# Performance work log

Hardware: AMD Instinct MI355X
Metric: run time of the kernel (lower is better)

## Reference

```python
import jax
import jax.numpy as jnp
from jax import lax

D_MODEL = 2048
BATCH = 32
SEQ = 256
DEPTH = 4
DEC_BATCH = 2
DEC_SEQ = 4096
PAST_LEN = 512

GRID_W = 64
N_MIXERS = 3
N_WIN = (DEPTH + 2) // 3
N_MLA = (DEPTH + 1) // 3
N_GLA = DEPTH // 3
Q_BLOCK = 128
EPS = 1e-6
ROPE_BASE = 10000.0
NEG = -1e30
WIN_HEADS = 16
WIN_KV_HEADS = 4
WIN_GROUP = WIN_HEADS // WIN_KV_HEADS
WIN_HEAD_DIM = D_MODEL // WIN_HEADS
WINDOW = 128
MLA_HEADS = 16
MLA_Q_RANK = 512
MLA_KV_RANK = 256
MLA_NOPE = 128
MLA_ROPE = 64
MLA_V = 128
MLA_SCALE = (MLA_NOPE + MLA_ROPE) ** -0.5
GLA_HEADS = 4
GLA_DK = D_MODEL // 2 // GLA_HEADS
GLA_DV = D_MODEL // GLA_HEADS
GLA_GATE_RANK = 16
GLA_TAU = 16.0
GLA_CHUNK = 64
FFN_HIDDEN = 4 * D_MODEL


def rmsnorm(x, g):
    xf = x.astype(jnp.float32)
    y = xf * lax.rsqrt(jnp.mean(xf * xf, axis=-1, keepdims=True) + EPS)
    return (y * g.astype(jnp.float32)).astype(x.dtype)


def modulation(cond, w, b):
    m = jax.nn.silu(cond) @ w + b
    return jnp.split(m[..., None, :], 6, axis=-1)


def modulate(x, g, shift, scale):
    return rmsnorm(x, g) * (1 + scale) + shift


def grid_positions(n_tokens):
    rows = n_tokens // GRID_W
    row = jnp.repeat(jnp.arange(rows, dtype=jnp.int32), GRID_W)
    col = jnp.tile(jnp.arange(GRID_W, dtype=jnp.int32), rows)
    return row, col


def rope_1d(x, pos):
    half = x.shape[-1] // 2
    inv_freq = ROPE_BASE ** (-jnp.arange(half, dtype=jnp.float32) / half)
    ang = pos.astype(jnp.float32)[:, None] * inv_freq[None, :]
    cos = jnp.cos(ang)[None, :, None, :]
    sin = jnp.sin(ang)[None, :, None, :]
    xf = x.astype(jnp.float32)
    x1, x2 = xf[..., :half], xf[..., half:]
    return jnp.concatenate([x1 * cos - x2 * sin, x2 * cos + x1 * sin], axis=-1).astype(x.dtype)


def axial_rope(x):
    row, col = grid_positions(x.shape[1])
    r = x.shape[-1] // 2
    return jnp.concatenate([rope_1d(x[..., :r], row), rope_1d(x[..., r:], col)], axis=-1)


def attn_core(q, k, v, valid, sink):
    s = jnp.einsum('bqhgd,bkhd->bhgqk', q, k, preferred_element_type=jnp.float32)
    if valid is not None:
        s = jnp.where(valid, s, NEG)
    if sink is not None:
        sk = jnp.broadcast_to(sink.astype(jnp.float32)[None, :, :, None, None], s.shape[:-1] + (1,))
        p = jax.nn.softmax(jnp.concatenate([s, sk], axis=-1), axis=-1)[..., :-1]
    else:
        p = jax.nn.softmax(s, axis=-1)
    return jnp.einsum('bhgqk,bkhe->bqhge', p.astype(v.dtype), v)


def dense_attention(q, k, v, sink):
    B, Lq = q.shape[:2]
    nb = Lq // Q_BLOCK
    qb = jnp.moveaxis(q.reshape((B, nb, Q_BLOCK) + q.shape[2:]), 1, 0)
    ob = lax.map(lambda qq: attn_core(qq, k, v, None, sink), qb)
    return jnp.moveaxis(ob, 0, 1).reshape((B, Lq) + ob.shape[3:])


def window_attention(q, k, v, k_ctx, v_ctx, sink):
    B, L = q.shape[:2]
    nb = L // Q_BLOCK
    Lc = k_ctx.shape[1]
    pad = ((0, 0), (Q_BLOCK, Q_BLOCK), (0, 0), (0, 0))
    kp, vp = jnp.pad(k, pad), jnp.pad(v, pad)
    qi = jnp.arange(Q_BLOCK)[:, None]
    kj = jnp.arange(3 * Q_BLOCK)[None, :] - Q_BLOCK
    rel_ok = jnp.abs(kj - qi) <= WINDOW
    ctx_ok = jnp.ones((Q_BLOCK, Lc), dtype=bool)

    def one_block(n):
        start = n * Q_BLOCK
        qq = lax.dynamic_slice_in_dim(q, start, Q_BLOCK, axis=1)
        kk = lax.dynamic_slice_in_dim(kp, start, 3 * Q_BLOCK, axis=1)
        vv = lax.dynamic_slice_in_dim(vp, start, 3 * Q_BLOCK, axis=1)
        key_pos = start + kj
        valid = rel_ok & (key_pos >= 0) & (key_pos < L)
        valid = jnp.concatenate([ctx_ok, valid], axis=1)
        return attn_core(qq, jnp.concatenate([k_ctx, kk], axis=1),
                         jnp.concatenate([v_ctx, vv], axis=1), valid, sink)

    ob = lax.map(one_block, jnp.arange(nb))
    return jnp.moveaxis(ob, 0, 1).reshape((B, L) + ob.shape[3:])


def win_qkv(h, w_qkv):
    B, L, _ = h.shape
    qkv = h @ w_qkv
    nq = WIN_HEADS * WIN_HEAD_DIM
    nkv = WIN_KV_HEADS * WIN_HEAD_DIM
    q = qkv[..., :nq].reshape(B, L, WIN_HEADS, WIN_HEAD_DIM)
    k = qkv[..., nq:nq + nkv].reshape(B, L, WIN_KV_HEADS, WIN_HEAD_DIM)
    v = qkv[..., nq + nkv:].reshape(B, L, WIN_KV_HEADS, WIN_HEAD_DIM)
    return q, k, v


def win_group(q):
    B, L = q.shape[:2]
    return (q * WIN_HEAD_DIM ** -0.5).reshape(B, L, WIN_KV_HEADS, WIN_GROUP, WIN_HEAD_DIM)


def win_context(h, w_qkv, sink, w_o):
    B, L, _ = h.shape
    q, k, v = win_qkv(h, w_qkv)
    o = dense_attention(win_group(q), k, v, sink.reshape(WIN_KV_HEADS, WIN_GROUP))
    return o.reshape(B, L, -1) @ w_o, k, v


def win_latent(h, k_ctx, v_ctx, w_qkv, sink, w_o):
    B, L, _ = h.shape
    q, k, v = win_qkv(h, w_qkv)
    q, k = axial_rope(q), axial_rope(k)
    o = window_attention(win_group(q), k, v, k_ctx, v_ctx, sink.reshape(WIN_KV_HEADS, WIN_GROUP))
    return o.reshape(B, L, -1) @ w_o


def mla_down(h, w_down, q_norm, kv_norm, w_uq):
    B, L, _ = h.shape
    d = h @ w_down
    cq = rmsnorm(d[..., :MLA_Q_RANK], q_norm)
    ckv = rmsnorm(d[..., MLA_Q_RANK:MLA_Q_RANK + MLA_KV_RANK], kv_norm)
    k_rope = d[..., MLA_Q_RANK + MLA_KV_RANK:]
    q = (cq @ w_uq).reshape(B, L, MLA_HEADS, MLA_NOPE + MLA_ROPE)
    return q, ckv, k_rope


def mla_expand(ckv, k_rope, w_ukv):
    B, L, _ = ckv.shape
    kv = (ckv @ w_ukv).reshape(B, L, MLA_HEADS, MLA_NOPE + MLA_V)
    k = jnp.concatenate([kv[..., :MLA_NOPE],
                         jnp.broadcast_to(k_rope[:, :, None, :], (B, L, MLA_HEADS, MLA_ROPE))], axis=-1)
    return k, kv[..., MLA_NOPE:]


def mla_attend(q, k, v, w_o):
    B, L = q.shape[:2]
    o = dense_attention((q * MLA_SCALE)[:, :, :, None, :], k, v, None)
    return o.reshape(B, L, -1) @ w_o


def mla_context(h, w_down, q_norm, w_uq, kv_norm, w_ukv, w_o):
    q, ckv, k_rope = mla_down(h, w_down, q_norm, kv_norm, w_uq)
    k, v = mla_expand(ckv, k_rope, w_ukv)
    return mla_attend(q, k, v, w_o), ckv, k_rope


def mla_latent(h, ckv_ctx, krope_ctx, w_down, q_norm, w_uq, kv_norm, w_ukv, w_o):
    q, ckv, k_rope = mla_down(h, w_down, q_norm, kv_norm, w_uq)
    q = jnp.concatenate([q[..., :MLA_NOPE], axial_rope(q[..., MLA_NOPE:])], axis=-1)
    k_rope = axial_rope(k_rope[:, :, None, :])[:, :, 0, :]
    k_c, v_c = mla_expand(ckv_ctx, krope_ctx, w_ukv)
    k_l, v_l = mla_expand(ckv, k_rope, w_ukv)
    return mla_attend(q, jnp.concatenate([k_c, k_l], axis=1), jnp.concatenate([v_c, v_l], axis=1), w_o)


def gla_log_gate(h, wa1, wa2, ba):
    z = (h @ wa1) @ wa2 + ba
    return jax.nn.log_sigmoid(z.astype(jnp.float32)) / GLA_TAU


def gla_chunk_scan(q, k, v, g, s0):
    B, H, L, _ = q.shape
    n = L // GLA_CHUNK

    def to_chunks(t):
        return jnp.moveaxis(t.reshape(B, H, n, GLA_CHUNK, t.shape[-1]), 2, 0)

    tri = jnp.tril(jnp.ones((GLA_CHUNK, GLA_CHUNK), dtype=bool))

    def step(s, inp):
        qc, kc, vc, gc = inp
        qc, kc, vc = qc.astype(jnp.float32), kc.astype(jnp.float32), vc.astype(jnp.float32)
        b = lax.cumsum(gc.astype(jnp.float32), axis=2)
        b_last = b[:, :, -1:, :]
        q_t = qc * jnp.exp(b)
        k_t = kc * jnp.exp(-b)
        a = jnp.where(tri, jnp.einsum('bhid,bhjd->bhij', q_t, k_t), 0.0)
        o = jnp.einsum('bhij,bhje->bhie', a, vc) + jnp.einsum('bhid,bhde->bhie', q_t, s)
        k_dec = kc * jnp.exp(b_last - b)
        s_new = jnp.exp(b_last)[:, :, 0, :, None] * s + jnp.einsum('bhjd,bhje->bhde', k_dec, vc)
        return s_new, o

    s_fin, o = lax.scan(step, s0.astype(jnp.float32), (to_chunks(q), to_chunks(k), to_chunks(v), to_chunks(g)))
    o = jnp.moveaxis(o, 0, 2).reshape(B, H, L, v.shape[-1])
    return o.astype(v.dtype), s_fin.astype(v.dtype)


def gla_mixer(h, s_f0, s_b0, w_in, wa1, wa2, ba, norm_g, w_o):
    B, L, _ = h.shape
    p = h @ w_in
    nk = GLA_HEADS * GLA_DK
    nv = GLA_HEADS * GLA_DV

    def heads(t, d):
        return t.reshape(B, L, GLA_HEADS, d).transpose(0, 2, 1, 3)

    q = heads(p[..., :nk], GLA_DK) * GLA_DK ** -0.5
    k = heads(p[..., nk:2 * nk], GLA_DK)
    v = heads(p[..., 2 * nk:2 * nk + nv], GLA_DV)
    r = p[..., 2 * nk + nv:]
    g_f = heads(gla_log_gate(h, wa1[0], wa2[0], ba[0]), GLA_DK)
    g_b = heads(gla_log_gate(h, wa1[1], wa2[1], ba[1]), GLA_DK)
    o_f, s_f = gla_chunk_scan(q, k, v, g_f, s_f0)
    flip = lambda t: jnp.flip(t, axis=2)
    o_b, s_b = gla_chunk_scan(flip(q), flip(k), flip(v), flip(g_b), s_b0)
    o = (o_f + flip(o_b)).transpose(0, 2, 1, 3)
    o = rmsnorm(o, norm_g).reshape(B, L, nv) * jax.nn.silu(r)
    return o @ w_o, s_f, s_b


def sqrelu_ffn(h, w1, w2):
    return jnp.square(jax.nn.relu(h @ w1)) @ w2


def setup_inputs(seed: int = 0) -> dict:
    key = jax.random.key(seed)
    ks = jax.random.split(key, 32)

# ... rest of the reference not shown
```

## Files before the change

kernel.hip:

```cpp
#include <hip/hip_runtime.h>
#include <cstdio>
#include <cstdint>
namespace pg8 {
#define PG8_LAS __attribute__((address_space(3)))
typedef unsigned short bf16_t;
typedef short bf16x8 __attribute__((ext_vector_type(8)));
typedef float f32x4 __attribute__((ext_vector_type(4)));
typedef unsigned u32x4 __attribute__((ext_vector_type(4)));
constexpr int BM = 256, BK = 64, HALF = 128, HTB = HALF * BK * 2  , STAGE_BYTES = 8 * HTB, NXCD = 8, WGM = 8;

__host__ __device__ __forceinline__ int lds_byte(int r, int c) { const int st = (r >> 4) * 2 + (c >> 5), rr = r & 15, cc = c & 31, ob = rr * 64 + cc * 2; return st * 1024 + (ob ^ (((ob >> 9) & 1) << 5)); }
__host__ __device__ __forceinline__ void stage_rc(int b, int& R, int& C) { const int st = b / 1024, sb = b % 1024, swz = sb ^ (((sb >> 9) & 1) << 5); R = (st >> 1) * 16 + swz / 64; C = (st & 1) * 32 + (swz % 64) / 2; }
__host__ __device__ __forceinline__ int perm32(int rho) { const int n = rho >> 4, i = rho & 15; return 8 * (i >> 2) + 4 * n + (i & 3); }

struct Unit { int pm, pn; };
struct Gemm { const bf16_t* A; const bf16_t* Bt; int M, N, K; };

struct StaticOrder {
    int nM, nN, nwg, G, c;
    __host__ __device__ void init(int M, int N, int G_, int c_) { nM = M / BM; nN = N / BM; nwg = nM * nN; G = G_; c = c_; }
    __host__ __device__ bool next(int i, Unit& u) const {
        const long L = (long)i * G + c; if (L >= nwg) return false;
        int wgid = (int)L; { const int q = nwg / NXCD, r = nwg % NXCD, xcd = wgid % NXCD, off = wgid / NXCD; wgid = (xcd < r ? xcd * (q + 1) : r * (q + 1) + (xcd - r) * q) + off; }
        const int nig = WGM * nN, gid = wgid / nig, fm = gid * WGM, gsz = (nM - fm) < WGM ? (nM - fm) : WGM;
// ... 198 lines not shown
        const unsigned old = xb_add(&bar[XB_XSUB(b.x)], 1u);
        const unsigned gen = old / nloc;
        if (old + 1u == (gen + 1u) * nloc) {
            __builtin_amdgcn_fence(__ATOMIC_RELEASE, "agent");
            asm volatile("s_waitcnt vmcnt(0)" ::: "memory");
            const unsigned og = xb_add(&bar[XB_TOP], 1u);
            const unsigned tg = og / nx;
            if (og + 1u == (tg + 1u) * nx) xb_add(&bar[XB_TOPGEN], 1u);
            else XB_SPIN(xb_ld(&bar[XB_TOPGEN]) == tg, bar);
            __builtin_amdgcn_fence(__ATOMIC_ACQUIRE, "agent");
            xb_add(&bar[XB_XGEN(b.x)], 1u);
            asm volatile("s_waitcnt vmcnt(0)" ::: "memory");
        } else {
            XB_SPIN(xb_ld(&bar[XB_XGEN(b.x)]) == gen, bar);
            __builtin_amdgcn_fence(__ATOMIC_ACQUIRE, "agent");
            asm volatile("s_waitcnt vmcnt(0)" ::: "memory");
        }
    }
    __syncthreads();
}

constexpr int NWAVES = 8;
constexpr int DM = 2048, MTOK = 16384, MP = 8192, FFH = 8192;
constexpr float EPS = 1e-6f;
constexpr size_t MiB = 1u << 20;
constexpr size_t WS_CTL = 0, CTL_ZERO_BYTES = 1 * MiB;
constexpr size_t WS_MOD = 1 * MiB;
constexpr size_t WS_TABW = 2 * MiB;
constexpr size_t WS_TABM = 2 * MiB + 65536;
constexpr size_t WS_W1T = 4 * MiB;
constexpr size_t WS_W2T = 132 * MiB;
constexpr size_t WS_WQKVT = 260 * MiB;
constexpr size_t WS_WWOT = 284 * MiB;
constexpr size_t WS_MWDT = 300 * MiB;
constexpr size_t WS_MWUQT = 304 * MiB;
constexpr size_t WS_MWUKVT = 307 * MiB;
constexpr size_t WS_MWOT = 309 * MiB;
constexpr size_t WS_GWINT = 317 * MiB;
constexpr size_t WS_GWOT = 342 * MiB;
constexpr size_t WS_CTXK = 350 * MiB;
constexpr size_t WS_CTXV = 352 * MiB;
constexpr size_t WS_X = 354 * MiB;
constexpr size_t WS_H = 482 * MiB;
constexpr size_t WS_AO = 546 * MiB;
constexpr size_t WS_SCR = 610 * MiB;
constexpr size_t WS_HID = WS_SCR;
constexpr size_t WS_WQ = WS_SCR, WS_WK = WS_SCR + 64 * MiB, WS_WV = WS_SCR + 80 * MiB;
constexpr size_t WS_MD = WS_SCR, WS_MCQ = WS_SCR + 64 * MiB, WS_MCKV = WS_SCR + 80 * MiB, WS_MKR = WS_SCR + 89 * MiB, WS_MQ = WS_SCR + 92 * MiB, WS_MKN = WS_SCR + 188 * MiB, WS_MV = WS_SCR + 256 * MiB;
constexpr size_t WS_GQ = WS_SCR, WS_GK = WS_SCR + 32 * MiB, WS_GV = WS_SCR + 64 * MiB, WS_GR = WS_SCR + 128 * MiB, WS_GU = WS_SCR + 192 * MiB,
                 WS_GQT = WS_SCR + 194 * MiB, WS_GKD = WS_SCR + 258 * MiB, WS_GAM = WS_SCR + 322 * MiB, WS_GDEC = WS_SCR + 338 * MiB, WS_GOF = WS_SCR + 340 * MiB, WS_GOB = WS_SCR + 468 * MiB;
constexpr size_t WS_END = WS_SCR + 596 * MiB;
constexpr size_t O_YP = 0, O_YS = 16777216, O_WK = 33554432, O_WV = 41943040, O_CKV = 50331648, O_KR = 52428800, O_GF = 52953088, O_GB = 69730304, O_END = 86507520;
constexpr int CW_BAR = 4096;
constexpr int RING_BYTES = 131072, MISC_OFF = RING_BYTES + 320, LDS_BYTES = 147456;

struct Args {
    const float* in[32]; float* out; unsigned char* ws; int ph_lo, ph_hi, li, pad;
};
enum { I_XP = 0, I_XS, I_C, I_CWK, I_CWV, I_CCKV, I_CKR, I_SGF, I_SGB, I_CCTX, I_ADAW, I_ADAB, I_NORMG, I_WQKV, I_SINK, I_WWO, I_MWD, I_MQN, I_MWUQ, I_MKVN, I_MWUKV, I_MWO,
       I_GWIN, I_GWA1, I_GWA2, I_GBA, I_GNORM, I_GWO, I_W1, I_W2, I_FNORM };

__device__ __forceinline__ int cond_of_pm(int pm) { return pm < 32 ? 0 : (pm >> 4) - 1; }

struct EpiResid {
    static constexpr bool PERM = true, AFTER_DRAIN = false;
    const float* xp; const float* xs; float* X; const float* gate; int first;
    __device__ __forceinline__ void operator()(const pg8::f32x4 (&acc)[2][2][4][2], const pg8::Unit& u, int wr, int wc, int fr, int fq) const {
        const int row0 = u.pm * 256 + wr * 64 + fr, col0 = u.pn * 256 + wc * 32 + 8 * fq;
        const float* gp = gate + (size_t)cond_of_pm(u.pm) * 12288 + col0;
        f32x4 gv[2][2];
#pragma unroll
        for (int bj = 0; bj < 2; ++bj)
#pragma unroll
            for (int n = 0; n < 2; ++n) gv[bj][n] = *(const f32x4*)(gp + bj * 128 + 4 * n);
#pragma unroll
        for (int ai = 0; ai < 2; ++ai)
#pragma unroll
            for (int m = 0; m < 4; ++m) {
                const int row = row0 + ai * 128 + m * 16;
                const float* sp = first ? (row < MP ? xp + (size_t)row * DM : xs + (size_t)(row - MP) * DM) : X + (size_t)row * DM;
                float* dp = X + (size_t)row * DM;
#pragma unroll
                for (int bj = 0; bj < 2; ++bj)
#pragma unroll
                    for (int n = 0; n < 2; ++n) {
                        const int c = col0 + bj * 128 + 4 * n;
                        const f32x4 xv = *(const f32x4*)(sp + c);
                        *(f32x4*)(dp + c) = xv + gv[bj][n] * acc[ai][bj][m][n];
                    }
            }
    }
};

struct EpiRelu2 {
    static constexpr bool PERM = true, AFTER_DRAIN = false;
    bf16* O; int ldc;
    __device__ __forceinline__ void operator()(const pg8::f32x4 (&acc)[2][2][4][2], const pg8::Unit& u, int wr, int wc, int fr, int fq) const {
        const int row0 = u.pm * 256 + wr * 64 + fr, col0 = u.pn * 256 + wc * 32 + 8 * fq;
#pragma unroll
        for (int ai = 0; ai < 2; ++ai)
#pragma unroll
            for (int m = 0; m < 4; ++m) {
                bf16* rp = O + (size_t)(row0 + ai * 128 + m * 16) * ldc + col0;
#pragma unroll
                for (int bj = 0; bj < 2; ++bj) {
                    f32x4 a = acc[ai][bj][m][0], b = acc[ai][bj][m][1];
                    a = __builtin_elementwise_max(a, (f32x4){0.f, 0.f, 0.f, 0.f}); b = __builtin_elementwise_max(b, (f32x4){0.f, 0.f, 0.f, 0.f});
                    a = a * a; b = b * b;
                    v4u w; w.x = cvtpk(a[0], a[1]); w.y = cvtpk(a[2], a[3]); w.z = cvtpk(b[0], b[1]); w.w = cvtpk(b[2], b[3]);
                    *(v4u*)(rp + bj * 128) = w;
// ... 91 lines not shown
    __device__ __forceinline__ void operator()(const pg8::f32x4 (&acc)[2][2][4][2], const pg8::Unit& u, int wr, int wc, int fr, int fq) const {
        const int row0 = u.pm * 256 + wr * 64 + fr, cl = u.pn * 128 + wc * 32 + 8 * fq;
#pragma unroll
        for (int ai = 0; ai < 2; ++ai)
#pragma unroll
            for (int m = 0; m < 4; ++m) {
                const size_t ro = (size_t)(row0 + ai * 128 + m * 16) * 2048 + cl;
                *(v4u*)(KN + ro) = pack8(acc[ai][0][m][0], acc[ai][0][m][1]);
                *(v4u*)(V + ro) = pack8(acc[ai][1][m][0], acc[ai][1][m][1]);
            }
    }
};

struct EpiGlaIn {
    static constexpr bool PERM = true, AFTER_DRAIN = false;
    bf16 *q, *k, *v, *r; float* uo;
    __device__ __forceinline__ void operator()(const pg8::f32x4 (&acc)[2][2][4][2], const pg8::Unit& u, int wr, int wc, int fr, int fq) const {
        const int row0 = u.pm * 256 + wr * 64 + fr, cl = wc * 32 + 8 * fq; const int pn = u.pn;
#pragma unroll
        for (int ai = 0; ai < 2; ++ai)
#pragma unroll
            for (int m = 0; m < 4; ++m) {
                const int row = row0 + ai * 128 + m * 16;
#pragma unroll
                for (int bj = 0; bj < 2; ++bj) {
                    f32x4 a = acc[ai][bj][m][0], b = acc[ai][bj][m][1];
                    const int c = pn * 256 + bj * 128 + cl;
                    if (pn < 4) { a = a * 0.0625f; b = b * 0.0625f; *(v4u*)(q + (size_t)row * 1024 + c) = pack8(a, b); }
                    else if (pn < 8) { *(v4u*)(k + (size_t)row * 1024 + (c - 1024)) = pack8(a, b); }
                    else if (pn < 16) { *(v4u*)(v + (size_t)row * 2048 + (c - 2048)) = pack8(a, b); }
                    else if (pn < 24) { *(v4u*)(r + (size_t)row * 2048 + (c - 4096)) = pack8(a, b); }
                    else if (bj == 0 && wc == 0) { float* op = uo + (size_t)row * 32 + 8 * fq; *(f32x4*)op = a; *(f32x4*)(op + 4) = b; }
                }
            }
    }
};

struct Frame {
    LAS unsigned char* lds; unsigned char* ldsg;
    int tid, lane, wave, G, bx;
    const float* const* in; float* out; unsigned char* ws;
};
#define WSP(T, off) ((T*)(F.ws + (off)))

__device__ __forceinline__ int perm_win(int p) { const int u = p >> 3, v = p & 7; return (u < 8 ? 0 : 64) + (u & 7) * 4 + (v & 3) + ((v & 4) ? 32 : 0); }
__device__ __forceinline__ int perm_mla(int p) { const int u = p >> 3, v = p & 7; return (u < 4 ? 0 : 32) + (u & 3) * 4 + (v & 3) + ((v & 4) ? 16 : 0); }
__device__ __forceinline__ int srcmap(int mode, int n) {
    if (mode == 1) { if (n >= 2560) return n; return (n & ~127) + perm_win(n & 127); }
    if (mode == 2) { if (n < 768) return n; if (n >= 832) return -1; return 768 + perm_mla(n - 768); }
    if (mode == 3) { const int hh = n / 192, p = n - hh * 192; if (p < 128) return n; return hh * 192 + 128 + perm_mla(p - 128); }
    return n;
}
__device__ __forceinline__ void tr_item(const float* W, int K, int Nsrc, int nblk, bf16* WT, int mode, LAS float* scr, int item, int lane) {
    const int kb = item / nblk, nb = item - kb * nblk, k0 = 64 * kb, n0 = 32 * nb;
    const int sc = srcmap(mode, n0 + (lane & 31));
#pragma unroll 8
    for (int i = 0; i < 32; ++i) { const int kk = 2 * i + (lane >> 5); scr[kk * 33 + (lane & 31)] = sc >= 0 ? W[(size_t)(k0 + kk) * Nsrc + sc] : 0.f; }
    LDS_WAIT(); asm volatile("" ::: "memory");
    const int c = lane & 7;
#pragma unroll
    for (int jj = 0; jj < 4; ++jj) { const int n = (lane >> 3) + 8 * jj; const LAS float* s = scr + (8 * c) * 33 + n;
        v4u o; o.x = pk2(s[0 * 33], s[1 * 33]); o.y = pk2(s[2 * 33], s[3 * 33]); o.z = pk2(s[4 * 33], s[5 * 33]); o.w = pk2(s[6 * 33], s[7 * 33]);
        *(GAS v4u*)(WT + (size_t)(n0 + n) * K + k0 + 8 * c) = o; }
    LDS_WAIT(); asm volatile("" ::: "memory");
}

__device__ __forceinline__ void p0_prologue(Frame& F) {
    const int tid = F.tid, lane = F.lane, wave = F.wave;
    for (int it = F.bx; it < 192; it += F.G) {
        const int l = it / 48, nb = it - l * 48;
        LAS float* sl = (LAS float*)F.lds; LAS float* red = sl + 3 * 2048;
        for (int e = tid; e < 3 * 2048; e += 512) { const int c = e >> 11, k = e & 2047; const float v = (c == 0) ? F.in[I_CCTX][k] : F.in[I_C][(c - 1) * 2048 + k]; sl[e] = v / (1.f + __expf(-v)); }
        __syncthreads();
        const float* Wp = F.in[I_ADAW] + ((size_t)l * 2048 + wave * 256) * 12288 + nb * 256 + lane * 4;
        f32x4 a0 = {0.f, 0.f, 0.f, 0.f}, a1 = a0, a2 = a0;
        for (int k = 0; k < 256; k += 8) {
            f32x4 w[8];
#pragma unroll
            for (int jj = 0; jj < 8; ++jj) w[jj] = *(const f32x4*)(Wp + (size_t)(k + jj) * 12288);
#pragma unroll
            for (int jj = 0; jj < 8; ++jj) { const int kk = wave * 256 + k + jj; a0 += w[jj] * sl[kk]; a1 += w[jj] * sl[2048 + kk]; a2 += w[jj] * sl[4096 + kk]; }
        }
        *(LAS f32x4*)(red + (wave * 3 + 0) * 256 + lane * 4) = a0; *(LAS f32x4*)(red + (wave * 3 + 1) * 256 + lane * 4) = a1; *(LAS f32x4*)(red + (wave * 3 + 2) * 256 + lane * 4) = a2;
        __syncthreads();
        for (int e = tid; e < 768; e += 512) { const int c = e >> 8, n = e & 255; float s = F.in[I_ADAB][l * 12288 + nb * 256 + n];
#pragma unroll
            for (int w8 = 0; w8 < 8; ++w8) s += red[(w8 * 3 + c) * 256 + n];
            WSP(float, WS_MOD)[(size_t)(l * 3 + c) * 12288 + nb * 256 + n] = s; }
        __syncthreads();
    }
    if (F.bx == F.G - 1) {
        for (int e = tid; e < 64 * 32; e += 512) { const int pos = e >> 5, i = e & 31; const float inv = exp2f(-(float)i * (13.287712379549449f / 32.f)); const float ang = (float)pos * inv;
            WSP(f32x2, WS_TABW)[e] = (f32x2){cosf(ang), sinf(ang)}; }
        for (int e = tid; e < 64 * 16; e += 512) { const int pos = e >> 4, i = e & 15; const float inv = exp2f(-(float)i * (13.287712379549449f / 16.f)); const float ang = (float)pos * inv;
            WSP(f32x2, WS_TABM)[e] = (f32x2){cosf(ang), sinf(ang)}; }
    }
    const int gt = F.bx * 512 + tid, NGT = F.G * 512;
    for (int e = gt; e < 2 * 2 * 512 * 512; e += NGT) {
        const int c = e & 511, pos = (e >> 9) & 511, b = (e >> 18) & 1, jj = e >> 19;
        const size_t sbase = (((size_t)b * 2 + jj) * 512 + pos) * 512;
        WSP(bf16, WS_CTXK)[e] = (bf16)f2bf(F.in[I_CWK][sbase + (c & ~127) + perm_win(c & 127)]);
        WSP(bf16, WS_CTXV)[e] = (bf16)f2bf(F.in[I_CWV][sbase + c]);
    }
    for (int e = gt; e < 256 * 2048; e += NGT) { const int n = e >> 11, k = e & 2047; float v = 0.f; if (n < 32) v = F.in[I_GWA1][((size_t)(n >> 4) * 2048 + k) * 16 + (n & 15)];
        WSP(bf16, WS_GWINT)[(size_t)(6144 + n) * 2048 + k] = (bf16)f2bf(v); }
    LAS float* scr = (LAS float*)(F.lds + wave * 16384);
    const int gw = F.bx * NWAVES + wave, NGW = F.G * NWAVES;
    constexpr int C_W1 = 32 * 256, C_W2 = 128 * 64, C_QKV = 32 * 96, C_WO = 32 * 64, C_MWD = 32 * 32, C_MUQ = 8 * 96, C_MUKV = 4 * 128, C_GWIN = 32 * 192;
    constexpr int NITEMS = 4 * C_W1 + 4 * C_W2 + 2 * C_QKV + 2 * C_WO + C_MWD + C_MUQ + C_MUKV + C_WO + C_GWIN + C_WO;
    for (int it = gw; it < NITEMS; it += NGW) {
        int r = it;
        if (r < 4 * C_W1) { const int l = r / C_W1; r -= l * C_W1; tr_item(F.in[I_W1] + (size_t)l * 2048 * 8192, 2048, 8192, 256, WSP(bf16, WS_W1T) + (size_t)l * 8192 * 2048, 0, scr, r, lane); continue; } r -= 4 * C_W1;
        if (r < 4 * C_W2) { const int l = r / C_W2; r -= l * C_W2; tr_item(F.in[I_W2] + (size_t)l * 8192 * 2048, 8192, 2048, 64, WSP(bf16, WS_W2T) + (size_t)l * 2048 * 8192, 0, scr, r, lane); continue; } r -= 4 * C_W2;
        if (r < 2 * C_QKV) { const int l = r / C_QKV; r -= l * C_QKV; tr_item(F.in[I_WQKV] + (size_t)l * 2048 * 3072, 2048, 3072, 96, WSP(bf16, WS_WQKVT) + (size_t)l * 3072 * 2048, 1, scr, r, lane); continue; } r -= 2 * C_QKV;
        if (r < 2 * C_WO) { const int l = r / C_WO; r -= l * C_WO; tr_item(F.in[I_WWO] + (size_t)l * 2048 * 2048, 2048, 2048, 64, WSP(bf16, WS_WWOT) + (size_t)l * 2048 * 2048, 0, scr, r, lane); continue; } r -= 2 * C_WO;
        if (r < C_MWD) { tr_item(F.in[I_MWD], 2048, 832, 32, WSP(bf16, WS_MWDT), 2, scr, r, lane); continue; } r -= C_MWD;
        if (r < C_MUQ) { tr_item(F.in[I_MWUQ], 512, 3072, 96, WSP(bf16, WS_MWUQT), 3, scr, r, lane); continue; } r -= C_MUQ;
        if (r < C_MUKV) { tr_item(F.in[I_MWUKV], 256, 4096, 128, WSP(bf16, WS_MWUKVT), 0, scr, r, lane); continue; } r -= C_MUKV;
        if (r < C_WO) { tr_item(F.in[I_MWO], 2048, 2048, 64, WSP(bf16, WS_MWOT), 0, scr, r, lane); continue; } r -= C_WO;
        if (r < C_GWIN) { tr_item(F.in[I_GWIN], 2048, 6144, 192, WSP(bf16, WS_GWINT), 0, scr, r, lane); continue; } r -= C_GWIN;
        tr_item(F.in[I_GWO], 2048, 2048, 64, WSP(bf16, WS_GWOT), 0, scr, r, lane);
    }
}

__device__ __forceinline__ const float* x_row(Frame& F, int L, int row) {
    return L == 0 ? (row < MP ? F.in[I_XP] + (size_t)row * DM : F.in[I_XS] + (size_t)(row - MP) * DM) : WSP(float, WS_X) + (size_t)row * DM;
}
__device__ __forceinline__ void mod_phase(Frame& F, int L, int which, int first) {
    const int gw = F.bx * NWAVES + F.wave, NGW = F.G * NWAVES, lane = F.lane;
    for (int rb = gw; rb < MTOK / 8; rb += NGW) {
        const int row0 = rb * 8, cond = row0 < MP ? 0 : (row0 >> 12) - 1;
        const float* mv = WSP(float, WS_MOD) + (size_t)(L * 3 + cond) * 12288 + (which ? 3 * 2048 : 0);
        const float* g = F.in[I_NORMG] + (size_t)(L * 2 + which) * 2048;
        f32x4 a[8], s[8];
#pragma unroll
        for (int jj = 0; jj < 8; ++jj) { const int col = 4 * lane + 256 * jj; const f32x4 gv = *(const f32x4*)(g + col), sc = *(const f32x4*)(mv + 2048 + col); s[jj] = *(const f32x4*)(mv + col); a[jj] = gv * (sc + 1.f); }
        for (int r = 0; r < 8; ++r) {
            const int row = row0 + r; const float* xr = x_row(F, first ? 0 : 1, row);
            f32x4 v[8]; float ss = 0.f;
#pragma unroll
            for (int jj = 0; jj < 8; ++jj) { v[jj] = *(const f32x4*)(xr + 4 * lane + 256 * jj); ss += (v[jj][0] * v[jj][0] + v[jj][1] * v[jj][1]) + (v[jj][2] * v[jj][2] + v[jj][3] * v[jj][3]); }
            const float rstd = rsqrtf(wave_sum(ss) * (1.f / 2048.f) + EPS);
            bf16* hr = WSP(bf16, WS_H) + (size_t)row * DM;
#pragma unroll
            for (int jj = 0; jj < 8; ++jj) { const f32x4 y = v[jj] * rstd * a[jj] + s[jj]; v2u w; w.x = cvtpk(y[0], y[1]); w.y = cvtpk(y[2], y[3]); *(v2u*)(hr + 4 * lane + 256 * jj) = w; }
        }
    }
}
__device__ __forceinline__ void final_phase(Frame& F) {
    const int gw = F.bx * NWAVES + F.wave, NGW = F.G * NWAVES, lane = F.lane;
    const float* g = F.in[I_FNORM];
    for (int row = gw; row < MTOK; row += NGW) {
        const float* xr = WSP(float, WS_X) + (size_t)row * DM;
        f32x4 v[8]; float ss = 0.f;
#pragma unroll
        for (int jj = 0; jj < 8; ++jj) { v[jj] = *(const f32x4*)(xr + 4 * lane + 256 * jj); ss += (v[jj][0] * v[jj][0] + v[jj][1] * v[jj][1]) + (v[jj][2] * v[jj][2] + v[jj][3] * v[jj][3]); }
        const float rstd = rsqrtf(wave_sum(ss) * (1.f / 2048.f) + EPS);
        float* orow = F.out + (size_t)row * DM;
#pragma unroll
        for (int jj = 0; jj < 8; ++jj) { const int col = 4 * lane + 256 * jj; *(f32x4*)(orow + col) = v[jj] * rstd * *(const f32x4*)(g + col); }
    }
}

namespace att {
constexpr int QBLK = 32, KVBLK = 64;
constexpr int SHM_V = 16384, SHM_K = 16384, SHM_KR = 8192;
constexpr int OFF_V = 0, OFF_K = 2 * SHM_V, OFF_KR = 2 * SHM_V + 2 * SHM_K, OFF_WS = OFF_KR + 2 * SHM_KR, OFF_QR = OFF_WS + NWAVES * 64 * 4, LDS_ATT = OFF_QR + NWAVES * 4096;
#define KSWZ(row, colB) ((row) * 256 + ((colB) ^ (((row) & 7) << 4)))
#define KRSWZ(row, chunk) ((row) * 128 + ((((chunk) ^ ((row) >> 1)) & 7) << 4))
__device__ __forceinline__ int crow(int r, int hi) { return (r & 3) + 8 * (r >> 2) + 4 * hi; }
template <int DQK> struct Cst { static constexpr float SCALE = DQK == 128 ? 0.088388347648318440f : 0.072168783648703220f; static constexpr float C = SCALE * 1.4426950408889634f; };
constexpr float THR = 8.f;

template <int DQK>
// ... 356 lines not shown
        for (int t = 0; t < 16; ++t) {
            const f32x4 dc = *(const LAS f32x4*)(L + ODEC + (16 * t + 4 * gq) * 4);
            S[t] = S[t] * dc;
#pragma unroll
            for (int ks = 0; ks < 2; ++ks) { const LAS char* kp = L + OK_ + (32 * ks + 4 * gq + (cl >> 2)) * PK + 32 * t + 8 * (cl & 3);
                const s16x4 lo = vtr(kp), hi = vtr(kp + 16 * PK); S[t] = MFMA16(CAT8(lo, hi), vb[ks], S[t]); }
        }
        __syncthreads();
        if (s + 1 < nch) { LWRITE(); }
        __syncthreads();
    }
    if (!sample) { float* so = F.out + (d == 0 ? O_GF : O_GB) + ((size_t)(seq * 4 + h) * 256) * 512 + sl * 128 + 16 * wave + cl;
#pragma unroll
        for (int t = 0; t < 16; ++t)
#pragma unroll
            for (int r = 0; r < 4; ++r) so[(size_t)(16 * t + 4 * gq + r) * 512] = S[t][r];
    }
#undef GLOAD
#undef LWRITE
}
__device__ __forceinline__ void gla_scan_phase(Frame& F) {
    const int NS = 64;
    if (F.G > 2 * NS) {
        if (F.bx < NS) { const int c = F.bx; gla_scan_item(F, 32 + (c >> 5), (c >> 3) & 3, (c >> 2) & 1, c & 3); }
        else for (int it = F.bx - NS; it < 1024; it += F.G - NS) gla_scan_item(F, it >> 5, (it >> 3) & 3, (it >> 2) & 1, it & 3);
    } else {
        for (int it = F.bx; it < 1024 + NS; it += F.G) { if (it < NS) gla_scan_item(F, 32 + (it >> 5), (it >> 3) & 3, (it >> 2) & 1, it & 3); else { const int i2 = it - NS; gla_scan_item(F, i2 >> 5, (i2 >> 3) & 3, (i2 >> 2) & 1, i2 & 3); } }
    }
}
__device__ __forceinline__ void gla_post_phase(Frame& F) {
    const int gw = F.bx * NWAVES + F.wave, NGW = F.G * NWAVES, lane = F.lane;
    const float* OFp = WSP(float, WS_GOF); const float* OBp = WSP(float, WS_GOB); const bf16* GR = WSP(bf16, WS_GR); bf16* AO = WSP(bf16, WS_AO); const float* gn = F.in[I_GNORM];
    for (int row = gw; row < MTOK; row += NGW) {
#pragma unroll
        for (int hh = 0; hh < 4; ++hh) {
            const size_t o0 = (size_t)row * 2048 + hh * 512 + 4 * lane;
            const f32x4 v0 = *(const f32x4*)(OFp + o0) + *(const f32x4*)(OBp + o0), v1 = *(const f32x4*)(OFp + o0 + 256) + *(const f32x4*)(OBp + o0 + 256);
            float ss = (v0[0] * v0[0] + v0[1] * v0[1]) + (v0[2] * v0[2] + v0[3] * v0[3]) + (v1[0] * v1[0] + v1[1] * v1[1]) + (v1[2] * v1[2] + v1[3] * v1[3]);
            const float rstd = rsqrtf(wave_sum(ss) * (1.f / 512.f) + EPS);
            const v2u r0 = *(const v2u*)(GR + o0), r1 = *(const v2u*)(GR + o0 + 256);
            f32x4 ra = {bf2f((unsigned short)(r0.x & 0xffff)), bf2f((unsigned short)(r0.x >> 16)), bf2f((unsigned short)(r0.y & 0xffff)), bf2f((unsigned short)(r0.y >> 16))};
            f32x4 rb = {bf2f((unsigned short)(r1.x & 0xffff)), bf2f((unsigned short)(r1.x >> 16)), bf2f((unsigned short)(r1.y & 0xffff)), bf2f((unsigned short)(r1.y >> 16))};
#pragma unroll
            for (int i = 0; i < 4; ++i) { ra[i] = ra[i] / (1.f + __expf(-ra[i])); rb[i] = rb[i] / (1.f + __expf(-rb[i])); }
            const f32x4 y0 = v0 * rstd * *(const f32x4*)(gn + 4 * lane) * ra, y1 = v1 * rstd * *(const f32x4*)(gn + 256 + 4 * lane) * rb;
            v2u w; w.x = cvtpk(y0[0], y0[1]); w.y = cvtpk(y0[2], y0[3]); *(v2u*)(AO + o0) = w;
            w.x = cvtpk(y1[0], y1[1]); w.y = cvtpk(y1[2], y1[3]); *(v2u*)(AO + o0 + 256) = w;
        }
    }
}

#ifndef MK_N_LAUNCHES
#define MK_N_LAUNCHES 1
#endif
constexpr int N_PHASES = 34;
__global__ void __launch_bounds__(NWAVES * 64, 2) mk_fwd(Args args) {
    extern __shared__ __attribute__((aligned(16))) unsigned char lds[];
    Frame F;
    F.lds = (LAS unsigned char*)lds; F.ldsg = lds;
    F.tid = threadIdx.x; F.lane = F.tid & 63; F.wave = __builtin_amdgcn_readfirstlane(F.tid >> 6);
    F.G = gridDim.x; F.bx = blockIdx.x;
    F.in = args.in; F.out = args.out; F.ws = args.ws;
    volatile LAS unsigned* MISC = (volatile LAS unsigned*)(F.lds + MISC_OFF);
    if (F.tid < 32) MISC[F.tid] = 0u;
    __syncthreads();
    const int lo = args.ph_lo, hi = args.ph_hi;
    const bool use_bar = (hi - lo) > 1;
    XcdBarrier bar; bar.bar = (unsigned*)(F.ws + WS_CTL) + CW_BAR + args.li * XCD_BAR_WORDS; bar.x = 0; bar.st = nullptr;
    if (use_bar) bar = xcd_barrier_post((unsigned*)(F.ws + WS_CTL) + CW_BAR + args.li * XCD_BAR_WORDS, MISC + 8);
#ifdef PH_ONLY
#define IN(k) ((k) == PH_ONLY && lo <= (k) && (k) < hi)
#else
#define IN(k) (lo <= (k) && (k) < hi)
#endif
#define SEAM(k) do { if (IN(k) && IN((k) + 1)) xcd_barrier(bar); } while (0)
    LAS unsigned char* ring = F.lds;

    if (IN(0)) { p0_prologue(F); } SEAM(0);

#define GEMM_PHASE(EpiT, epi, Aptr, Bptr, M_, N_, K_) do { pg8::Gemm g{(const pg8::bf16_t*)(Aptr), (const pg8::bf16_t*)(Bptr), (M_), (N_), (K_)}; pg8::StaticOrder S; S.init((M_), (N_), F.G, F.bx); \
        pg8::gemm_phase<EpiT, pg8::StaticOrder, true, true>(ring, g, S, epi); } while (0)

#define LAYER_TAIL(P, L, WOT) \
    if (IN((P))) { EpiResid E{F.in[I_XP], F.in[I_XS], WSP(float, WS_X), WSP(float, WS_MOD) + (size_t)((L) * 3) * 12288 + 2 * 2048, (L) == 0 ? 1 : 0}; \
        GEMM_PHASE(EpiResid, E, WSP(bf16, WS_AO), (WOT), MTOK, DM, DM); } SEAM((P)); \
    if (IN((P) + 1)) { mod_phase(F, (L), 1, 0); } SEAM((P) + 1); \
    if (IN((P) + 2)) { EpiRelu2 E{WSP(bf16, WS_HID), FFH}; GEMM_PHASE(EpiRelu2, E, WSP(bf16, WS_H), WSP(bf16, WS_W1T) + (size_t)(L) * FFH * DM, MTOK, FFH, DM); } SEAM((P) + 2); \
    if (IN((P) + 3)) { EpiResid E{F.in[I_XP], F.in[I_XS], WSP(float, WS_X), WSP(float, WS_MOD) + (size_t)((L) * 3) * 12288 + 5 * 2048, 0}; \
        GEMM_PHASE(EpiResid, E, WSP(bf16, WS_HID), WSP(bf16, WS_W2T) + (size_t)(L) * DM * FFH, MTOK, DM, FFH); } SEAM((P) + 3);

#define WIN_LAYER(P, L, J) \
    if (IN((P))) { mod_phase(F, (L), 0, (L) == 0 ? 1 : 0); } SEAM((P)); \
    if (IN((P) + 1)) { EpiQkvWin E{WSP(bf16, WS_WQ), WSP(bf16, WS_WK), WSP(bf16, WS_WV), F.out + O_WK, F.out + O_WV, (J), WSP(f32x2, WS_TABW)}; \
        GEMM_PHASE(EpiQkvWin, E, WSP(bf16, WS_H), WSP(bf16, WS_WQKVT) + (size_t)(J) * 3072 * DM, MTOK, 3072, DM); } SEAM((P) + 1); \
    if (IN((P) + 2)) { attn_win_phase(F, (J)); } SEAM((P) + 2); \
    LAYER_TAIL((P) + 3, (L), WSP(bf16, WS_WWOT) + (size_t)(J) * DM * DM)

    WIN_LAYER(1, 0, 0)
    if (IN(8)) { mod_phase(F, 1, 0, 0); } SEAM(8);
    if (IN(9)) { EpiF32 E{WSP(float, WS_MD), 1024}; GEMM_PHASE(EpiF32, E, WSP(bf16, WS_H), WSP(bf16, WS_MWDT), MTOK, 1024, DM); } SEAM(9);
    if (IN(10)) { mla_norm_phase(F); } SEAM(10);
    if (IN(11)) {
        { EpiMlaQ E{WSP(bf16, WS_MQ), WSP(f32x2, WS_TABM)}; GEMM_PHASE(EpiMlaQ, E, WSP(bf16, WS_MCQ), WSP(bf16, WS_MWUQT), MTOK, 3072, 512); }
        { EpiMlaKV E{WSP(bf16, WS_MKN), WSP(bf16, WS_MV)}; GEMM_PHASE(EpiMlaKV, E, WSP(bf16, WS_MCKV), WSP(bf16, WS_MWUKVT), MTOK + 1024, 4096, 256); }
    } SEAM(11);
    if (IN(12)) { attn_mla_phase(F); } SEAM(12);
    LAYER_TAIL(13, 1, WSP(bf16, WS_MWOT))
    if (IN(17)) { mod_phase(F, 2, 0, 0); } SEAM(17);
    if (IN(18)) { EpiGlaIn E{WSP(bf16, WS_GQ), WSP(bf16, WS_GK), WSP(bf16, WS_GV), WSP(bf16, WS_GR), WSP(float, WS_GU)}; GEMM_PHASE(EpiGlaIn, E, WSP(bf16, WS_H), WSP(bf16, WS_GWINT), MTOK, 6400, DM); } SEAM(18);
    if (IN(19)) { gla_prep_phase(F); } SEAM(19);
    if (IN(20)) { gla_scan_phase(F); } SEAM(20);
    if (IN(21)) { gla_post_phase(F); } SEAM(21);
    LAYER_TAIL(22, 2, WSP(bf16, WS_GWOT))
    WIN_LAYER(26, 3, 1)
    if (IN(33)) { final_phase(F); }
#undef IN
#undef SEAM
}

extern "C" void kernel_launch(void* const* d_in, const int* in_sizes, int n_in, void* d_out, int out_size, void* d_ws, size_t ws_size, hipStream_t stream) {
    static int grid = 0;
    if (grid == 0) {
        if (n_in != 31 || (size_t)out_size != O_END || ws_size < WS_END) { fprintf(stderr, "kernel_launch: shape mismatch n_in %d out %d ws %zu (need %zu)\n", n_in, out_size, ws_size, (size_t)WS_END); grid = -1; return; }
        int dev = 0, cus = 0, per_cu = 0;
        if (hipGetDevice(&dev) != hipSuccess || hipDeviceGetAttribute(&cus, hipDeviceAttributeMultiprocessorCount, dev) != hipSuccess) { grid = -1; return; }
        if (hipFuncSetAttribute((const void*)mk_fwd, hipFuncAttributeMaxDynamicSharedMemorySize, LDS_BYTES) != hipSuccess) { fprintf(stderr, "kernel_launch: hipFuncSetAttribute failed\n"); grid = -1; return; }
        if (hipOccupancyMaxActiveBlocksPerMultiprocessor(&per_cu, (const void*)mk_fwd, NWAVES * 64, LDS_BYTES) != hipSuccess || per_cu < 1) fprintf(stderr, "kernel_launch: occupancy query says %d\n", per_cu);
        (void)hipGetLastError();
        grid = cus;
    }
    if (grid < 0) return;
    if (hipMemsetAsync((char*)d_ws + WS_CTL, 0, CTL_ZERO_BYTES, stream) != hipSuccess) return;
    Args a{};
    for (int i = 0; i < 31; ++i) a.in[i] = (const float*)d_in[i];
    a.in[31] = nullptr;
    a.out = (float*)d_out; a.ws = (unsigned char*)d_ws; a.pad = 0;
#if MK_N_LAUNCHES == 1
    a.ph_lo = 0; a.ph_hi = N_PHASES; a.li = 0;
    hipLaunchKernelGGL(mk_fwd, dim3(grid), dim3(NWAVES * 64), LDS_BYTES, stream, a);
#else
    for (int p = 0; p < N_PHASES; ++p) { a.ph_lo = p; a.ph_hi = p + 1; a.li = 0; hipLaunchKernelGGL(mk_fwd, dim3(grid), dim3(NWAVES * 64), LDS_BYTES, stream, a); }
#endif
}
```

Before: 7.408 ms.

## Vectorize weight-transpose prologue, balance its items, split MLA up-projection phase

The weight transpose in the prologue now processes 64x64 tiles with float4 global loads and a padded 65-stride LDS scratch, replacing scalar loads of 32-wide tiles. When the grid has 256 blocks, the transposed items are handed out with an explicit balanced schedule. The two MLA up-projection GEMMs are split into separate phases with a barrier between them. The change also adds a probe mechanism (PROBE_MASK dry-run replay) that is off by default, and turns the GEMM K argument into a scalar register via an asm barrier.

```diff
diff --git a/kernel.hip b/kernel.hip
--- a/kernel.hip
+++ b/kernel.hip
@@ -274,10 +274,10 @@
 constexpr size_t WS_END = WS_SCR + 596 * MiB;
 constexpr size_t O_YP = 0, O_YS = 16777216, O_WK = 33554432, O_WV = 41943040, O_CKV = 50331648, O_KR = 52428800, O_GF = 52953088, O_GB = 69730304, O_END = 86507520;
 constexpr int CW_BAR = 4096;
-constexpr int RING_BYTES = 131072, MISC_OFF = RING_BYTES + 320, LDS_BYTES = 147456;
+constexpr int RING_BYTES = 131072, MISC_OFF = 135168 + 320, LDS_BYTES = 147456;
 
 struct Args {
-    const float* in[32]; float* out; unsigned char* ws; int ph_lo, ph_hi, li, pad;
+    const float* in[32]; float* out; unsigned char* ws; int ph_lo, ph_hi, li, pad; unsigned long long rep_mask; int rep_n, pad2;
 };
 enum { I_XP = 0, I_XS, I_C, I_CWK, I_CWV, I_CCKV, I_CKR, I_SGF, I_SGB, I_CCTX, I_ADAW, I_ADAB, I_NORMG, I_WQKV, I_SINK, I_WWO, I_MWD, I_MQN, I_MWUQ, I_MKVN, I_MWUKV, I_MWO,
        I_GWIN, I_GWA1, I_GWA2, I_GBA, I_GNORM, I_GWO, I_W1, I_W2, I_FNORM };
@@ -475,15 +475,20 @@
     return n;
 }
 __device__ __forceinline__ void tr_item(const float* W, int K, int Nsrc, int nblk, bf16* WT, int mode, LAS float* scr, int item, int lane) {
-    const int kb = item / nblk, nb = item - kb * nblk, k0 = 64 * kb, n0 = 32 * nb;
-    const int sc = srcmap(mode, n0 + (lane & 31));
-#pragma unroll 8
-    for (int i = 0; i < 32; ++i) { const int kk = 2 * i + (lane >> 5); scr[kk * 33 + (lane & 31)] = sc >= 0 ? W[(size_t)(k0 + kk) * Nsrc + sc] : 0.f; }
+    const int kb = item / nblk, nb = item - kb * nblk, k0 = 64 * kb, n0 = 64 * nb;
+    const int ln = (lane & 15) * 4, lk = lane >> 4;
+    const int sc = srcmap(mode, n0 + ln);
+    f32x4 v[16];
+    const float* Wp = W + (size_t)(k0 + lk) * Nsrc + (sc >= 0 ? sc : 0);
+#pragma unroll
+    for (int i = 0; i < 16; ++i) v[i] = sc >= 0 ? *(const f32x4*)(Wp + (size_t)(4 * i) * Nsrc) : (f32x4){0.f, 0.f, 0.f, 0.f};
+#pragma unroll
+    for (int i = 0; i < 16; ++i) { LAS float* d = scr + (4 * i + lk) * 65 + ln; d[0] = v[i][0]; d[1] = v[i][1]; d[2] = v[i][2]; d[3] = v[i][3]; }
     LDS_WAIT(); asm volatile("" ::: "memory");
     const int c = lane & 7;
 #pragma unroll
-    for (int jj = 0; jj < 4; ++jj) { const int n = (lane >> 3) + 8 * jj; const LAS float* s = scr + (8 * c) * 33 + n;
-        v4u o; o.x = pk2(s[0 * 33], s[1 * 33]); o.y = pk2(s[2 * 33], s[3 * 33]); o.z = pk2(s[4 * 33], s[5 * 33]); o.w = pk2(s[6 * 33], s[7 * 33]);
+    for (int jj = 0; jj < 8; ++jj) { const int n = (lane >> 3) + 8 * jj; const LAS float* s = scr + (8 * c) * 65 + n;
+        v4u o; o.x = pk2(s[0 * 65], s[1 * 65]); o.y = pk2(s[2 * 65], s[3 * 65]); o.z = pk2(s[4 * 65], s[5 * 65]); o.w = pk2(s[6 * 65], s[7 * 65]);
         *(GAS v4u*)(WT + (size_t)(n0 + n) * K + k0 + 8 * c) = o; }
     LDS_WAIT(); asm volatile("" ::: "memory");
 }
@@ -527,22 +532,25 @@
     }
     for (int e = gt; e < 256 * 2048; e += NGT) { const int n = e >> 11, k = e & 2047; float v = 0.f; if (n < 32) v = F.in[I_GWA1][((size_t)(n >> 4) * 2048 + k) * 16 + (n & 15)];
         WSP(bf16, WS_GWINT)[(size_t)(6144 + n) * 2048 + k] = (bf16)f2bf(v); }
-    LAS float* scr = (LAS float*)(F.lds + wave * 16384);
+    LAS float* scr = (LAS float*)(F.lds + wave * 16640);
+    constexpr int C_W1 = 32 * 128, C_W2 = 128 * 32, C_QKV = 32 * 48, C_WO = 32 * 32, C_MWD = 32 * 16, C_MUQ = 8 * 48, C_MUKV = 4 * 64, C_GWIN = 32 * 96;
+    constexpr int NITEMS = 4 * C_W1 + 4 * C_W2 + 2 * C_QKV + 2 * C_WO + C_MWD + C_MUQ + C_MUKV + C_WO + C_GWIN + C_WO;
+    const bool bal = (F.G == 256); constexpr int NA = 19, NITA = 256 * NWAVES * NA;
     const int gw = F.bx * NWAVES + wave, NGW = F.G * NWAVES;
-    constexpr int C_W1 = 32 * 256, C_W2 = 128 * 64, C_QKV = 32 * 96, C_WO = 32 * 64, C_MWD = 32 * 32, C_MUQ = 8 * 96, C_MUKV = 4 * 128, C_GWIN = 32 * 192;
-    constexpr int NITEMS = 4 * C_W1 + 4 * C_W2 + 2 * C_QKV + 2 * C_WO + C_MWD + C_MUQ + C_MUKV + C_WO + C_GWIN + C_WO;
-    for (int it = gw; it < NITEMS; it += NGW) {
+    const int nmine = bal ? (NA + (F.bx >= 192 ? (NITEMS - NITA - ((F.bx - 192) * NWAVES + wave) + 511) / 512 : 0)) : (NITEMS - gw + NGW - 1) / NGW;
+    for (int q = 0; q < nmine; ++q) {
+        const int it = bal ? (q < NA ? gw + q * NGW : NITA + ((F.bx - 192) * NWAVES + wave) + (q - NA) * 512) : gw + q * NGW;
         int r = it;
-        if (r < 4 * C_W1) { const int l = r / C_W1; r -= l * C_W1; tr_item(F.in[I_W1] + (size_t)l * 2048 * 8192, 2048, 8192, 256, WSP(bf16, WS_W1T) + (size_t)l * 8192 * 2048, 0, scr, r, lane); continue; } r -= 4 * C_W1;
-        if (r < 4 * C_W2) { const int l = r / C_W2; r -= l * C_W2; tr_item(F.in[I_W2] + (size_t)l * 8192 * 2048, 8192, 2048, 64, WSP(bf16, WS_W2T) + (size_t)l * 2048 * 8192, 0, scr, r, lane); continue; } r -= 4 * C_W2;
-        if (r < 2 * C_QKV) { const int l = r / C_QKV; r -= l * C_QKV; tr_item(F.in[I_WQKV] + (size_t)l * 2048 * 3072, 2048, 3072, 96, WSP(bf16, WS_WQKVT) + (size_t)l * 3072 * 2048, 1, scr, r, lane); continue; } r -= 2 * C_QKV;
-        if (r < 2 * C_WO) { const int l = r / C_WO; r -= l * C_WO; tr_item(F.in[I_WWO] + (size_t)l * 2048 * 2048, 2048, 2048, 64, WSP(bf16, WS_WWOT) + (size_t)l * 2048 * 2048, 0, scr, r, lane); continue; } r -= 2 * C_WO;
-        if (r < C_MWD) { tr_item(F.in[I_MWD], 2048, 832, 32, WSP(bf16, WS_MWDT), 2, scr, r, lane); continue; } r -= C_MWD;
-        if (r < C_MUQ) { tr_item(F.in[I_MWUQ], 512, 3072, 96, WSP(bf16, WS_MWUQT), 3, scr, r, lane); continue; } r -= C_MUQ;
-        if (r < C_MUKV) { tr_item(F.in[I_MWUKV], 256, 4096, 128, WSP(bf16, WS_MWUKVT), 0, scr, r, lane); continue; } r -= C_MUKV;
-        if (r < C_WO) { tr_item(F.in[I_MWO], 2048, 2048, 64, WSP(bf16, WS_MWOT), 0, scr, r, lane); continue; } r -= C_WO;
-        if (r < C_GWIN) { tr_item(F.in[I_GWIN], 2048, 6144, 192, WSP(bf16, WS_GWINT), 0, scr, r, lane); continue; } r -= C_GWIN;
-        tr_item(F.in[I_GWO], 2048, 2048, 64, WSP(bf16, WS_GWOT), 0, scr, r, lane);
+        if (r < 4 * C_W1) { const int l = r / C_W1; r -= l * C_W1; tr_item(F.in[I_W1] + (size_t)l * 2048 * 8192, 2048, 8192, 128, WSP(bf16, WS_W1T) + (size_t)l * 8192 * 2048, 0, scr, r, lane); continue; } r -= 4 * C_W1;
+        if (r < 4 * C_W2) { const int l = r / C_W2; r -= l * C_W2; tr_item(F.in[I_W2] + (size_t)l * 8192 * 2048, 8192, 2048, 32, WSP(bf16, WS_W2T) + (size_t)l * 2048 * 8192, 0, scr, r, lane); continue; } r -= 4 * C_W2;
+        if (r < 2 * C_QKV) { const int l = r / C_QKV; r -= l * C_QKV; tr_item(F.in[I_WQKV] + (size_t)l * 2048 * 3072, 2048, 3072, 48, WSP(bf16, WS_WQKVT) + (size_t)l * 3072 * 2048, 1, scr, r, lane); continue; } r -= 2 * C_QKV;
+        if (r < 2 * C_WO) { const int l = r / C_WO; r -= l * C_WO; tr_item(F.in[I_WWO] + (size_t)l * 2048 * 2048, 2048, 2048, 32, WSP(bf16, WS_WWOT) + (size_t)l * 2048 * 2048, 0, scr, r, lane); continue; } r -= 2 * C_WO;
+        if (r < C_MWD) { tr_item(F.in[I_MWD], 2048, 832, 16, WSP(bf16, WS_MWDT), 2, scr, r, lane); continue; } r -= C_MWD;
+        if (r < C_MUQ) { tr_item(F.in[I_MWUQ], 512, 3072, 48, WSP(bf16, WS_MWUQT), 3, scr, r, lane); continue; } r -= C_MUQ;
+        if (r < C_MUKV) { tr_item(F.in[I_MWUKV], 256, 4096, 64, WSP(bf16, WS_MWUKVT), 0, scr, r, lane); continue; } r -= C_MUKV;
+        if (r < C_WO) { tr_item(F.in[I_MWO], 2048, 2048, 32, WSP(bf16, WS_MWOT), 0, scr, r, lane); continue; } r -= C_WO;
+        if (r < C_GWIN) { tr_item(F.in[I_GWIN], 2048, 6144, 96, WSP(bf16, WS_GWINT), 0, scr, r, lane); continue; } r -= C_GWIN;
+        tr_item(F.in[I_GWO], 2048, 2048, 32, WSP(bf16, WS_GWOT), 0, scr, r, lane);
     }
 }
 
@@ -1005,8 +1013,14 @@
 
 #ifndef MK_N_LAUNCHES
 #define MK_N_LAUNCHES 1
+#ifndef PG8_ALIGN
+#define PG8_ALIGN true
 #endif
-constexpr int N_PHASES = 34;
+#ifndef PG8_SP2
+#define PG8_SP2 true
+#endif
+#endif
+constexpr int N_PHASES = 35;
 __global__ void __launch_bounds__(NWAVES * 64, 2) mk_fwd(Args args) {
     extern __shared__ __attribute__((aligned(16))) unsigned char lds[];
     Frame F;
@@ -1029,44 +1043,46 @@
 #define SEAM(k) do { if (IN(k) && IN((k) + 1)) xcd_barrier(bar); } while (0)
     LAS unsigned char* ring = F.lds;
 
-    if (IN(0)) { p0_prologue(F); } SEAM(0);
-
-#define GEMM_PHASE(EpiT, epi, Aptr, Bptr, M_, N_, K_) do { pg8::Gemm g{(const pg8::bf16_t*)(Aptr), (const pg8::bf16_t*)(Bptr), (M_), (N_), (K_)}; pg8::StaticOrder S; S.init((M_), (N_), F.G, F.bx); \
-        pg8::gemm_phase<EpiT, pg8::StaticOrder, true, true>(ring, g, S, epi); } while (0)
+#ifndef PROBE_MASK
+#define PROBE_MASK 0ull
+#endif
+    constexpr unsigned long long REP_MASK = PROBE_MASK;
+#define PHASE(k, ...) if (IN(k)) { if (((REP_MASK >> (k)) & 1ull) != 0ull) { const bool dry_ = true; (void)dry_; __VA_ARGS__ xcd_barrier(bar); } { const bool dry_ = false; (void)dry_; __VA_ARGS__ } } SEAM(k);
+#define GATE(L, q) (dry_ ? (const float*)(F.ws + WS_CTL + 524288) : WSP(float, WS_MOD) + (size_t)((L) * 3) * 12288 + (q) * 2048)
+    PHASE(0, p0_prologue(F);)
+
+#define GEMM_PHASE(EpiT, epi, Aptr, Bptr, M_, N_, K_) do { int kk_ = (K_); asm volatile("" : "+s"(kk_)); pg8::Gemm g{(const pg8::bf16_t*)(Aptr), (const pg8::bf16_t*)(Bptr), (M_), (N_), kk_}; pg8::StaticOrder S; S.init((M_), (N_), F.G, F.bx); \
+        pg8::gemm_phase<EpiT, pg8::StaticOrder, PG8_ALIGN, PG8_SP2>(ring, g, S, epi); } while (0)
 
 #define LAYER_TAIL(P, L, WOT) \
-    if (IN((P))) { EpiResid E{F.in[I_XP], F.in[I_XS], WSP(float, WS_X), WSP(float, WS_MOD) + (size_t)((L) * 3) * 12288 + 2 * 2048, (L) == 0 ? 1 : 0}; \
-        GEMM_PHASE(EpiResid, E, WSP(bf16, WS_AO), (WOT), MTOK, DM, DM); } SEAM((P)); \
-    if (IN((P) + 1)) { mod_phase(F, (L), 1, 0); } SEAM((P) + 1); \
-    if (IN((P) + 2)) { EpiRelu2 E{WSP(bf16, WS_HID), FFH}; GEMM_PHASE(EpiRelu2, E, WSP(bf16, WS_H), WSP(bf16, WS_W1T) + (size_t)(L) * FFH * DM, MTOK, FFH, DM); } SEAM((P) + 2); \
-    if (IN((P) + 3)) { EpiResid E{F.in[I_XP], F.in[I_XS], WSP(float, WS_X), WSP(float, WS_MOD) + (size_t)((L) * 3) * 12288 + 5 * 2048, 0}; \
-        GEMM_PHASE(EpiResid, E, WSP(bf16, WS_HID), WSP(bf16, WS_W2T) + (size_t)(L) * DM * FFH, MTOK, DM, FFH); } SEAM((P) + 3);
+    PHASE((P), EpiResid E{F.in[I_XP], F.in[I_XS], WSP(float, WS_X), GATE((L), 2), (L) == 0 ? 1 : 0}; GEMM_PHASE(EpiResid, E, WSP(bf16, WS_AO), (WOT), MTOK, DM, DM);) \
+    PHASE((P) + 1, mod_phase(F, (L), 1, 0);) \
+    PHASE((P) + 2, EpiRelu2 E{WSP(bf16, WS_HID), FFH}; GEMM_PHASE(EpiRelu2, E, WSP(bf16, WS_H), WSP(bf16, WS_W1T) + (size_t)(L) * FFH * DM, MTOK, FFH, DM);) \
+    PHASE((P) + 3, EpiResid E{F.in[I_XP], F.in[I_XS], WSP(float, WS_X), GATE((L), 5), 0}; GEMM_PHASE(EpiResid, E, WSP(bf16, WS_HID), WSP(bf16, WS_W2T) + (size_t)(L) * DM * FFH, MTOK, DM, FFH);)
 
 #define WIN_LAYER(P, L, J) \
-    if (IN((P))) { mod_phase(F, (L), 0, (L) == 0 ? 1 : 0); } SEAM((P)); \
-    if (IN((P) + 1)) { EpiQkvWin E{WSP(bf16, WS_WQ), WSP(bf16, WS_WK), WSP(bf16, WS_WV), F.out + O_WK, F.out + O_WV, (J), WSP(f32x2, WS_TABW)}; \
-        GEMM_PHASE(EpiQkvWin, E, WSP(bf16, WS_H), WSP(bf16, WS_WQKVT) + (size_t)(J) * 3072 * DM, MTOK, 3072, DM); } SEAM((P) + 1); \
-    if (IN((P) + 2)) { attn_win_phase(F, (J)); } SEAM((P) + 2); \
+    PHASE((P), mod_phase(F, (L), 0, (L) == 0 ? 1 : 0);) \
+    PHASE((P) + 1, EpiQkvWin E{WSP(bf16, WS_WQ), WSP(bf16, WS_WK), WSP(bf16, WS_WV), F.out + O_WK, F.out + O_WV, (J), WSP(f32x2, WS_TABW)}; \
+        GEMM_PHASE(EpiQkvWin, E, WSP(bf16, WS_H), WSP(bf16, WS_WQKVT) + (size_t)(J) * 3072 * DM, MTOK, 3072, DM);) \
+    PHASE((P) + 2, attn_win_phase(F, (J));) \
     LAYER_TAIL((P) + 3, (L), WSP(bf16, WS_WWOT) + (size_t)(J) * DM * DM)
 
     WIN_LAYER(1, 0, 0)
-    if (IN(8)) { mod_phase(F, 1, 0, 0); } SEAM(8);
-    if (IN(9)) { EpiF32 E{WSP(float, WS_MD), 1024}; GEMM_PHASE(EpiF32, E, WSP(bf16, WS_H), WSP(bf16, WS_MWDT), MTOK, 1024, DM); } SEAM(9);
-    if (IN(10)) { mla_norm_phase(F); } SEAM(10);
-    if (IN(11)) {
-        { EpiMlaQ E{WSP(bf16, WS_MQ), WSP(f32x2, WS_TABM)}; GEMM_PHASE(EpiMlaQ, E, WSP(bf16, WS_MCQ), WSP(bf16, WS_MWUQT), MTOK, 3072, 512); }
-        { EpiMlaKV E{WSP(bf16, WS_MKN), WSP(bf16, WS_MV)}; GEMM_PHASE(EpiMlaKV, E, WSP(bf16, WS_MCKV), WSP(bf16, WS_MWUKVT), MTOK + 1024, 4096, 256); }
-    } SEAM(11);
-    if (IN(12)) { attn_mla_phase(F); } SEAM(12);
-    LAYER_TAIL(13, 1, WSP(bf16, WS_MWOT))
-    if (IN(17)) { mod_phase(F, 2, 0, 0); } SEAM(17);
-    if (IN(18)) { EpiGlaIn E{WSP(bf16, WS_GQ), WSP(bf16, WS_GK), WSP(bf16, WS_GV), WSP(bf16, WS_GR), WSP(float, WS_GU)}; GEMM_PHASE(EpiGlaIn, E, WSP(bf16, WS_H), WSP(bf16, WS_GWINT), MTOK, 6400, DM); } SEAM(18);
-    if (IN(19)) { gla_prep_phase(F); } SEAM(19);
-    if (IN(20)) { gla_scan_phase(F); } SEAM(20);
-    if (IN(21)) { gla_post_phase(F); } SEAM(21);
-    LAYER_TAIL(22, 2, WSP(bf16, WS_GWOT))
-    WIN_LAYER(26, 3, 1)
-    if (IN(33)) { final_phase(F); }
+    PHASE(8, mod_phase(F, 1, 0, 0);)
+    PHASE(9, EpiF32 E{WSP(float, WS_MD), 1024}; GEMM_PHASE(EpiF32, E, WSP(bf16, WS_H), WSP(bf16, WS_MWDT), MTOK, 1024, DM);)
+    PHASE(10, mla_norm_phase(F);)
+    PHASE(11, EpiMlaQ E{WSP(bf16, WS_MQ), WSP(f32x2, WS_TABM)}; GEMM_PHASE(EpiMlaQ, E, WSP(bf16, WS_MCQ), WSP(bf16, WS_MWUQT), MTOK, 3072, 512);)
+    PHASE(12, EpiMlaKV E{WSP(bf16, WS_MKN), WSP(bf16, WS_MV)}; GEMM_PHASE(EpiMlaKV, E, WSP(bf16, WS_MCKV), WSP(bf16, WS_MWUKVT), MTOK + 1024, 4096, 256);)
+    PHASE(13, attn_mla_phase(F);)
+    LAYER_TAIL(14, 1, WSP(bf16, WS_MWOT))
+    PHASE(18, mod_phase(F, 2, 0, 0);)
+    PHASE(19, EpiGlaIn E{WSP(bf16, WS_GQ), WSP(bf16, WS_GK), WSP(bf16, WS_GV), WSP(bf16, WS_GR), WSP(float, WS_GU)}; GEMM_PHASE(EpiGlaIn, E, WSP(bf16, WS_H), WSP(bf16, WS_GWINT), MTOK, 6400, DM);)
+    PHASE(20, gla_prep_phase(F);)
+    PHASE(21, gla_scan_phase(F);)
+    PHASE(22, gla_post_phase(F);)
+    LAYER_TAIL(23, 2, WSP(bf16, WS_GWOT))
+    WIN_LAYER(27, 3, 1)
+    PHASE(34, final_phase(F);)
 #undef IN
 #undef SEAM
 }
@@ -1087,7 +1103,7 @@
     Args a{};
     for (int i = 0; i < 31; ++i) a.in[i] = (const float*)d_in[i];
     a.in[31] = nullptr;
-    a.out = (float*)d_out; a.ws = (unsigned char*)d_ws; a.pad = 0;
+    a.out = (float*)d_out; a.ws = (unsigned char*)d_ws; a.pad = 0; a.rep_mask = 0ull; a.rep_n = 1; a.pad2 = 0;
 #if MK_N_LAUNCHES == 1
     a.ph_lo = 0; a.ph_hi = N_PHASES; a.li = 0;
     hipLaunchKernelGGL(mk_fwd, dim3(grid), dim3(NWAVES * 64), LDS_BYTES, stream, a);
```

New measurement: 7.269 ms. About the same (-1.9%).
